# Kernel tuning notes

Measured on AMD Instinct MI355X. Metric: run time of the kernel, lower is better.

The kernel has to match this reference:

```python
"""One inference step (DEPTH layers) of a hybrid streaming encoder trunk.

Each layer (sandwich RMSNorm around every sub-layer):
  h = x + 0.5 * post1(SwiGLU_1(pre1(x)))                 macaron half-step FFN
  n = pre_mix(h); [z_a | x_b] = n @ w_in                  one combined input projection
  a = gMLP spatial gating over 128-position chunks       (4 head groups x 128 ch)
  b = S5 diagonal complex SSM + half-GLU                  (32 groups x 16 ch, P=64)
  h = h + post_mix(concat(norm(a), norm(b)) @ w_out)      one output projection
  y = h + 0.5 * post2(SwiGLU_2(pre2(h)))                 macaron half-step FFN

Inputs:
  x_prompt (BATCH, SEQ, D_MODEL): first SEQ frames of BATCH new streams.
  x_sample (DEC_BATCH, DEC_SEQ, D_MODEL): next frames of DEC_BATCH running streams
     (positions PAST_LEN..PAST_LEN+DEC_SEQ-1; PAST_LEN is a multiple of 128).
  state_ssm_re, state_ssm_im (DEPTH, DEC_BATCH, B_GROUPS, B_STATE): carried S5 state.
  followed by the per-layer weights (leading DEPTH axis).

Returns the tuple
  (y_prompt (BATCH, SEQ, D_MODEL),
   y_sample (DEC_BATCH, DEC_SEQ, D_MODEL),
   state_ssm_re_prompt (DEPTH, BATCH, B_GROUPS, B_STATE),
   state_ssm_im_prompt (DEPTH, BATCH, B_GROUPS, B_STATE),
   state_ssm_re_sample (DEPTH, DEC_BATCH, B_GROUPS, B_STATE),
   state_ssm_im_sample (DEPTH, DEC_BATCH, B_GROUPS, B_STATE),
   state_gmlp_v_sample (DEPTH, DEC_BATCH, DEC_SEQ, A_WIDTH))
The prompt leaves no gMLP rows (SEQ ends on a 128-chunk boundary); the sample
frames open a new 128-chunk, so their normalised v rows are the new gMLP state.
"""
import math
import jax, jax.numpy as jnp
from jax import lax

D_MODEL = 1024
BATCH = 2
SEQ = 16384
DEPTH = 1
DEC_BATCH = 8
DEC_SEQ = 16

CHUNK = 64
D_FF = 2816
A_WIDTH = 512
A_HEADS = 4
A_HEAD_DIM = A_WIDTH // A_HEADS
A_CHUNK = 128
B_WIDTH = 512
B_GROUP = 16
B_GROUPS = B_WIDTH // B_GROUP
B_STATE = 64
D_MIX = A_WIDTH + B_WIDTH
D_IN = 2 * A_WIDTH + B_WIDTH
EPS = 1e-6
DT_MIN = 1e-3
DT_MAX = 1e-1


def _rmsnorm(x, g):
    xf = x.astype(jnp.float32)
    y = xf * lax.rsqrt(jnp.mean(xf * xf, axis=-1, keepdims=True) + EPS)
    return (y * g.astype(jnp.float32)).astype(x.dtype)


def _swiglu(x, w_gate, w_up, w_down):
    return (jax.nn.silu(x @ w_gate) * (x @ w_up)) @ w_down


def _gmlp_mixer(z, g_v, w_s, b_s):
    bsz, length, _ = z.shape
    z = jax.nn.gelu(z)
    u, v = jnp.split(z, 2, axis=-1)
    v = _rmsnorm(v.reshape(bsz, length, A_HEADS, A_HEAD_DIM), g_v.reshape(A_HEADS, A_HEAD_DIM))
    c = min(length, A_CHUNK)
    mask = jnp.tril(jnp.ones((c, c), dtype=bool))
    ws = jnp.where(mask, w_s[:, :c, :c], 0)
    vc = v.reshape(bsz, length // c, c, A_HEADS, A_HEAD_DIM)
    s = jnp.einsum('hts,bnshd->bnthd', ws, vc) + b_s[:, :c].T[None, None, :, :, None]
    out = u * s.reshape(bsz, length, A_WIDTH)
    return out, v.reshape(bsz, length, A_WIDTH)


def _s5_mixer(xb, s0, lam_re, lam_im, log_dt, b_re, b_im, c_re, c_im, d_skip, w_glu, b_glu):
    bsz, length, _ = xb.shape
    f32 = jnp.float32
    lam = lax.complex(lam_re.astype(f32), lam_im.astype(f32))
    dt = jnp.exp(log_dt.astype(f32))[:, None]
    lam_bar = jnp.exp(lam * dt)
    b_bar = ((lam_bar - 1.0) / lam)[:, :, None] * lax.complex(b_re.astype(f32), b_im.astype(f32))
    c_mat = lax.complex(c_re.astype(f32), c_im.astype(f32))
    u = xb.astype(f32).reshape(bsz, length, B_GROUPS, B_GROUP)
    bu = jnp.einsum('gpn,blgn->blgp', b_bar, u.astype(jnp.complex64))
    bu = bu.at[:, 0].add(lam_bar[None] * s0)
    a = jnp.broadcast_to(lam_bar, bu.shape)

    def combine(left, right):
        a_l, b_l = left
        a_r, b_r = right
        return a_l * a_r, a_r * b_l + b_r

    _, states = lax.associative_scan(combine, (a, bu), axis=1)
    y = jnp.einsum('gnp,blgp->blgn', c_mat, states).real + d_skip.astype(f32).reshape(B_GROUPS, B_GROUP) * u
    y = jax.nn.gelu(y.reshape(bsz, length, B_WIDTH))
    y = y * jax.nn.sigmoid(y @ w_glu.astype(f32) + b_glu.astype(f32))
    return y.astype(xb.dtype), states[:, -1]


def _layer(x, s0, g_ffn1_pre, w_ffn1_gate, w_ffn1_up, w_ffn1_down, g_ffn1_post,
           g_mix_pre, w_in, gmlp_g_v, gmlp_w_s, gmlp_b_s,
           s5_lam_re, s5_lam_im, s5_log_dt, s5_b_re, s5_b_im, s5_c_re, s5_c_im, s5_d,
           s5_w_glu, s5_b_glu, g_a_out, g_b_out, w_out, g_mix_post,
           g_ffn2_pre, w_ffn2_gate, w_ffn2_up, w_ffn2_down, g_ffn2_post):
    h = x + 0.5 * _rmsnorm(_swiglu(_rmsnorm(x, g_ffn1_pre), w_ffn1_gate, w_ffn1_up, w_ffn1_down), g_ffn1_post)
    proj = _rmsnorm(h, g_mix_pre) @ w_in
    a_out, v_rows = _gmlp_mixer(proj[..., :2 * A_WIDTH], gmlp_g_v, gmlp_w_s, gmlp_b_s)
    b_out, s_last = _s5_mixer(proj[..., 2 * A_WIDTH:], s0, s5_lam_re, s5_lam_im, s5_log_dt,
                              s5_b_re, s5_b_im, s5_c_re, s5_c_im, s5_d, s5_w_glu, s5_b_glu)
    mixed = jnp.concatenate([_rmsnorm(a_out, g_a_out), _rmsnorm(b_out, g_b_out)], axis=-1) @ w_out
    h = h + _rmsnorm(mixed, g_mix_post)
    h = h + 0.5 * _rmsnorm(_swiglu(_rmsnorm(h, g_ffn2_pre), w_ffn2_gate, w_ffn2_up, w_ffn2_down), g_ffn2_post)
    return h, v_rows, s_last


def setup_inputs(seed: int = 0) -> dict:
    key = jax.random.key(seed)
    ks = iter(jax.random.split(key, 64))
    f32 = jnp.float32

    def nrm(shape, scale):
        return scale * jax.random.normal(next(ks), shape, f32)

    def gain(n):
        return 1.0 + nrm((DEPTH, n), 0.02)

    L = DEPTH
    inp = {}
    inp['x_prompt'] = nrm((BATCH, SEQ, D_MODEL), 1.0)
    inp['x_sample'] = nrm((DEC_BATCH, DEC_SEQ, D_MODEL), 1.0)
    inp['state_ssm_re'] = nrm((L, DEC_BATCH, B_GROUPS, B_STATE), 0.1)
    inp['state_ssm_im'] = nrm((L, DEC_BATCH, B_GROUPS, B_STATE), 0.1)
    inp['g_ffn1_pre'] = gain(D_MODEL)
    inp['w_ffn1_gate'] = nrm((L, D_MODEL, D_FF), D_MODEL ** -0.5)
    inp['w_ffn1_up'] = nrm((L, D_MODEL, D_FF), D_MODEL ** -0.5)
    inp['w_ffn1_down'] = nrm((L, D_FF, D_MODEL), D_FF ** -0.5)
    inp['g_ffn1_post'] = gain(D_MODEL)
    inp['g_mix_pre'] = gain(D_MODEL)
    inp['w_in'] = nrm((L, D_MODEL, D_IN), D_MODEL ** -0.5)
    inp['gmlp_g_v'] = gain(A_WIDTH)
    inp['gmlp_w_s'] = nrm((L, A_HEADS, A_CHUNK, A_CHUNK), A_CHUNK ** -0.5)
    inp['gmlp_b_s'] = 1.0 + nrm((L, A_HEADS, A_CHUNK), 0.02)
    inp['s5_lam_re'] = -0.5 + nrm((L, B_GROUPS, B_STATE), 0.01)
    inp['s5_lam_im'] = jnp.pi * jnp.arange(B_STATE, dtype=f32) + nrm((L, B_GROUPS, B_STATE), 0.01)
    inp['s5_log_dt'] = jax.random.uniform(next(ks), (L, B_GROUPS), f32, math.log(DT_MIN), math.log(DT_MAX))
    inp['s5_b_re'] = nrm((L, B_GROUPS, B_STATE, B_GROUP), (2.0 * B_GROUP) ** -0.5)
    inp['s5_b_im'] = nrm((L, B_GROUPS, B_STATE, B_GROUP), (2.0 * B_GROUP) ** -0.5)
    inp['s5_c_re'] = nrm((L, B_GROUPS, B_GROUP, B_STATE), (2.0 * B_STATE) ** -0.5)
    inp['s5_c_im'] = nrm((L, B_GROUPS, B_GROUP, B_STATE), (2.0 * B_STATE) ** -0.5)
    inp['s5_d'] = nrm((L, B_WIDTH), 1.0)
    inp['s5_w_glu'] = nrm((L, B_WIDTH, B_WIDTH), B_WIDTH ** -0.5)
    inp['s5_b_glu'] = nrm((L, B_WIDTH), 0.02)
    inp['g_a_out'] = gain(A_WIDTH)
    inp['g_b_out'] = gain(B_WIDTH)
    inp['w_out'] = nrm((L, D_MIX, D_MODEL), D_MIX ** -0.5)
    inp['g_mix_post'] = gain(D_MODEL)
    inp['g_ffn2_pre'] = gain(D_MODEL)
    inp['w_ffn2_gate'] = nrm((L, D_MODEL, D_FF), D_MODEL ** -0.5)
    inp['w_ffn2_up'] = nrm((L, D_MODEL, D_FF), D_MODEL ** -0.5)
    inp['w_ffn2_down'] = nrm((L, D_FF, D_MODEL), D_FF ** -0.5)
    inp['g_ffn2_post'] = gain(D_MODEL)
    return inp


def reference(x_prompt, x_sample, state_ssm_re, state_ssm_im,
              g_ffn1_pre, w_ffn1_gate, w_ffn1_up, w_ffn1_down, g_ffn1_post,
              g_mix_pre, w_in, gmlp_g_v, gmlp_w_s, gmlp_b_s,
              s5_lam_re, s5_lam_im, s5_log_dt, s5_b_re, s5_b_im, s5_c_re, s5_c_im, s5_d,
              s5_w_glu, s5_b_glu, g_a_out, g_b_out, w_out, g_mix_post,
              g_ffn2_pre, w_ffn2_gate, w_ffn2_up, w_ffn2_down, g_ffn2_post):
    if x_sample.shape[1] > CHUNK:
        raise ValueError('a later-chunk request holds at most CHUNK frames')
    weights = (g_ffn1_pre, w_ffn1_gate, w_ffn1_up, w_ffn1_down, g_ffn1_post,
               g_mix_pre, w_in, gmlp_g_v, gmlp_w_s, gmlp_b_s,
               s5_lam_re, s5_lam_im, s5_log_dt, s5_b_re, s5_b_im, s5_c_re, s5_c_im, s5_d,
               s5_w_glu, s5_b_glu, g_a_out, g_b_out, w_out, g_mix_post,
               g_ffn2_pre, w_ffn2_gate, w_ffn2_up, w_ffn2_down, g_ffn2_post)
    y_p, y_s = x_prompt, x_sample
    fin_p_list, fin_s_list, v_s_list = [], [], []
    for l in range(DEPTH):
        lw = [w[l] for w in weights]
        s0_p = jnp.zeros((x_prompt.shape[0], B_GROUPS, B_STATE), jnp.complex64)
        s0_s = lax.complex(state_ssm_re[l].astype(jnp.float32), state_ssm_im[l].astype(jnp.float32))
        y_p, _, fin_p = _layer(y_p, s0_p, *lw)
        y_s, v_s, fin_s = _layer(y_s, s0_s, *lw)
        fin_p_list.append(fin_p)
        fin_s_list.append(fin_s)
        v_s_list.append(v_s)
    fin_p = jnp.stack(fin_p_list)
    fin_s = jnp.stack(fin_s_list)
    sdt = state_ssm_re.dtype
    state_ssm_re_prompt = fin_p.real.astype(sdt)
    state_ssm_im_prompt = fin_p.imag.astype(sdt)
    state_ssm_re_sample = fin_s.real.astype(sdt)
    state_ssm_im_sample = fin_s.imag.astype(sdt)
    state_gmlp_v_sample = jnp.stack(v_s_list)
    return (y_p, y_s, state_ssm_re_prompt, state_ssm_im_prompt, state_ssm_re_sample, state_ssm_im_sample, state_gmlp_v_sample)
```

## Files before the change

### kernel.hip

```cpp
#include <hip/hip_runtime.h>
#include <hip/hip_cooperative_groups.h>
#include <cstdio>
#include <cstdint>
namespace cg = cooperative_groups;
__device__ __forceinline__ int fresh_tid() { int t = (int)threadIdx.x; asm volatile("" : "+v"(t)); return t; }
namespace pg8 {
#define PG8_LAS __attribute__((address_space(3)))
typedef unsigned short bf16_t;
typedef short bf16x8 __attribute__((ext_vector_type(8)));
typedef float f32x4 __attribute__((ext_vector_type(4)));
typedef unsigned u32x4 __attribute__((ext_vector_type(4)));
constexpr int BM = 256, BK = 64, HALF = 128, HTB = HALF * BK * 2  , STAGE_BYTES = 8 * HTB, NXCD = 8, WGM = 8;

__host__ __device__ __forceinline__ int lds_byte(int r, int c) { const int st = (r >> 4) * 2 + (c >> 5), rr = r & 15, cc = c & 31, ob = rr * 64 + cc * 2; return st * 1024 + (ob ^ (((ob >> 9) & 1) << 5)); }
__host__ __device__ __forceinline__ void stage_rc(int b, int& R, int& C) { const int st = b / 1024, sb = b % 1024, swz = sb ^ (((sb >> 9) & 1) << 5); R = (st >> 1) * 16 + swz / 64; C = (st & 1) * 32 + (swz % 64) / 2; }
__host__ __device__ __forceinline__ int perm32(int rho) { const int n = rho >> 4, i = rho & 15; return 8 * (i >> 2) + 4 * n + (i & 3); }

struct Unit { int pm, pn; };
struct Gemm { const bf16_t* A; const bf16_t* Bt; int M, N, K; };

struct StaticOrder {
    int nM, nN, nwg, G, c;
    __host__ __device__ void init(int M, int N, int G_, int c_) { nM = M / BM; nN = N / BM; nwg = nM * nN; G = G_; c = c_; }
    __host__ __device__ bool next(int i, Unit& u) const {
// ... 165 lines not shown
#pragma unroll
                    for (int n = 0; n < 2; ++n) acc[a][b][m][n] = (f32x4){0.f, 0.f, 0.f, 0.f};
        cur = nxt; cA = nA; cB = nB; ++ui;
        if constexpr (ALIGN_EPI) { if (wr == 1) PG8_BAR; }
    }
    PG8_WAIT_V(0);
    if constexpr (!ALIGN_EPI) { if (wr == 0) PG8_BAR; }
    PG8_BAR;
    if constexpr (Epi::AFTER_DRAIN) { E.fused(acc, cur, wr, wc, fr, fq, lds, wid, lane); S.done(cur); }
#undef PG8_SA
#undef PG8_SB
#undef PG8_STAGE
#undef PG8_LDA
#undef PG8_LDB
#undef PG8_MMA
#undef PG8_WAIT_V
#undef PG8_WAIT_L
#undef PG8_BAR
#undef PG8_SCHED
}
}

constexpr int DM = 1024, SEQ = 16384, NBATCH = 2, MPROMPT = NBATCH * SEQ, DEC_B = 8, DEC_S = 16;
constexpr int M = MPROMPT + DEC_B * DEC_S;
constexpr int MPAD = 33024;
constexpr int DFF = 2816, DIN = 1536, AW = 512, BWD = 512, NG = 32, NP = 64, GN = 16;
constexpr int NTILE = M / 128;
constexpr float EPS = 1e-6f;
constexpr int NWAVES = 8, NTHREADS = 512;

constexpr size_t MiB = 1u << 20;
constexpr size_t WS_WGU1 = 1 * MiB, WS_WD1 = 12 * MiB, WS_WIN = 18 * MiB, WS_WGLU = 21 * MiB, WS_WOUT = 22 * MiB, WS_WGU2 = 24 * MiB, WS_WD2 = 35 * MiB;
constexpr size_t WS_WEFF = 41 * MiB, WS_BB = 42 * MiB, WS_CM = 42 * MiB + 131072, WS_LAM = 42 * MiB + 262144, WS_E = 43 * MiB;
constexpr size_t WS_XN = 48 * MiB, WS_D = 113 * MiB, WS_H = 178 * MiB, WS_Z = 178 * MiB, WS_YB = 275 * MiB, WS_MIX = 356 * MiB, WS_END = 421 * MiB;
static_assert(WS_XN + (size_t)MPAD * DM * 2 <= WS_D && WS_D + (size_t)MPAD * DM * 2 <= WS_H && WS_H + (size_t)MPAD * DFF * 2 <= WS_MIX, "ws map");
static_assert(WS_Z + (size_t)MPAD * DIN * 2 <= WS_YB && WS_YB + (size_t)MPAD * BWD * 2 <= WS_H + (size_t)MPAD * DFF * 2 && WS_MIX + (size_t)MPAD * DM * 2 <= WS_END, "ws map 2");
static_assert(WS_E + (size_t)NTILE * NG * NP * 8 <= WS_XN, "ws map 3");

constexpr size_t OFF_Y = 0, OFF_SRE_P = (size_t)M * DM, OFF_SIM_P = OFF_SRE_P + NBATCH * NG * NP, OFF_SRE_S = OFF_SIM_P + NBATCH * NG * NP,
                 OFF_SIM_S = OFF_SRE_S + DEC_B * NG * NP, OFF_V_S = OFF_SIM_S + DEC_B * NG * NP;

constexpr int GEMM_LDS = 131072;
constexpr int S5_ROW = 132;
constexpr int S5_WAVE_BYTES = 32 * S5_ROW * 4;
constexpr int VT_STRIDE = 136;
constexpr int LDS_BYTES = 147456;
static_assert(NWAVES * S5_WAVE_BYTES <= LDS_BYTES && 128 * VT_STRIDE * 2 + 4096 <= LDS_BYTES, "lds map");

#define LAS __attribute__((address_space(3)))
typedef unsigned short bf16;
typedef float v4f __attribute__((ext_vector_type(4)));
typedef float v2f __attribute__((ext_vector_type(2)));
typedef float v16f __attribute__((ext_vector_type(16)));
typedef unsigned v4u __attribute__((ext_vector_type(4)));
typedef unsigned v2u __attribute__((ext_vector_type(2)));
typedef short bfx8 __attribute__((ext_vector_type(8)));
#define LDS_FENCE() asm volatile("s_waitcnt lgkmcnt(0)" ::: "memory")

using pg8::cvt_pk_bf16; using pg8::bf_lo; using pg8::bf_hi; using pg8::gelu_t;

__device__ __forceinline__ float wave_sum(float v) {
#pragma unroll
    for (int o = 1; o < 64; o <<= 1) v += __shfl_xor(v, o);
    return v;
}
__device__ __forceinline__ bf16 f2bf(float f) { return (bf16)(cvt_pk_bf16(f, 0.f) & 0xffffu); }


__device__ __forceinline__ double dexp(double x) {
    const double y = x * (1.0 / 256.0); double t = 1.0;
#pragma unroll
    for (int i = 12; i >= 1; --i) t = 1.0 + t * y / (double)i;
#pragma unroll
    for (int i = 0; i < 8; ++i) t = t * t;
    return t;
}
__device__ __forceinline__ void dsincos(double x, double& s, double& c) {
    const double twopi = 6.283185307179586476925286766559;
    const double k = rint(x / twopi); const double r = x - k * twopi, r2 = r * r;
    double ts = r, tc = 1.0; s = r; c = 1.0;
#pragma unroll
    for (int i = 1; i <= 15; ++i) { tc = -tc * r2 / (double)((2 * i - 1) * (2 * i)); ts = -ts * r2 / (double)((2 * i) * (2 * i + 1)); c += tc; s += ts; }
}

typedef const float* cfp_t;
typedef __attribute__((address_space(4))) cfp_t const* kin_t;
__device__ __forceinline__ const float* karg_in(int i) {
    auto k = __builtin_amdgcn_kernarg_segment_ptr();
    asm volatile("" : "+s"(k));
    return ((kin_t)k)[i];
}
struct Ctx {
    __device__ __forceinline__ const float* in(int i) const { return karg_in(i); }
    __device__ __forceinline__ float* out() const { return (float*)karg_in(33); }
    __device__ __forceinline__ unsigned char* ws() const { return (unsigned char*)karg_in(34); }
#define WSP(name, T, off) __device__ __forceinline__ T* name() const { return (T*)(ws() + (off)); }
    WSP(Wgu1, bf16, WS_WGU1) WSP(Wd1, bf16, WS_WD1) WSP(Win, bf16, WS_WIN) WSP(Wglu, bf16, WS_WGLU) WSP(Wout, bf16, WS_WOUT) WSP(Wgu2, bf16, WS_WGU2) WSP(Wd2, bf16, WS_WD2)
    WSP(Weff, bf16, WS_WEFF) WSP(BB, bf16, WS_BB) WSP(CM, bf16, WS_CM) WSP(XN, bf16, WS_XN) WSP(D, bf16, WS_D) WSP(H, bf16, WS_H) WSP(Z, bf16, WS_Z) WSP(YB, bf16, WS_YB) WSP(MIX, bf16, WS_MIX)
    WSP(LAM, float, WS_LAM) WSP(E, float, WS_E)
// ... 56 lines not shown
    o.z = cvt_pk_bf16(v[4] * r * g1.x, v[5] * r * g1.y); o.w = cvt_pk_bf16(v[6] * r * g1.z, v[7] * r * g1.w);
    *(v4u*)(row + 8 * lane) = o;
}

__device__ __forceinline__ void p0_prologue(const Ctx& C, LAS unsigned char* lds, int wave, int lane, int tid) {
    LAS float* scr = (LAS float*)(lds + wave * 16384);
    const int gw = blockIdx.x * NWAVES + wave, NGW = gridDim.x * NWAVES;
    constexpr int I_GU = (DM / 64) * (DFF / 32), I_D = (DFF / 64) * (DM / 32), I_IN = (DM / 64) * (DIN / 32), I_GLU = (BWD / 64) * (BWD / 32), I_OUT = (DM / 64) * (DM / 32);
    constexpr int NITEMS = 4 * I_GU + 2 * I_D + I_IN + I_GLU + I_OUT;
    for (int it = gw; it < NITEMS; it += NGW) {
        int r = it;
        if (r < I_GU) { p0_matrix_item(C.in(5), DM, DFF, C.Wgu1(), 1, r, scr, lane); continue; } r -= I_GU;
        if (r < I_GU) { p0_matrix_item(C.in(6), DM, DFF, C.Wgu1(), 2, r, scr, lane); continue; } r -= I_GU;
        if (r < I_GU) { p0_matrix_item(C.in(29), DM, DFF, C.Wgu2(), 1, r, scr, lane); continue; } r -= I_GU;
        if (r < I_GU) { p0_matrix_item(C.in(30), DM, DFF, C.Wgu2(), 2, r, scr, lane); continue; } r -= I_GU;
        if (r < I_D) { p0_matrix_item(C.in(7), DFF, DM, C.Wd1(), 0, r, scr, lane); continue; } r -= I_D;
        if (r < I_D) { p0_matrix_item(C.in(31), DFF, DM, C.Wd2(), 0, r, scr, lane); continue; } r -= I_D;
        if (r < I_IN) { p0_matrix_item(C.in(10), DM, DIN, C.Win(), 0, r, scr, lane); continue; } r -= I_IN;
        if (r < I_GLU) { p0_matrix_item(C.in(22), BWD, BWD, C.Wglu(), 0, r, scr, lane); continue; } r -= I_GLU;
        p0_matrix_item(C.in(26), DM, DM, C.Wout(), 0, r, scr, lane);
    }
    for (int m = gw; m < M; m += NGW) row_xn(xrow_ptr(C, m), C.in(4), C.XN() + (size_t)m * DM, lane);
    const int gt = blockIdx.x * NTHREADS + tid, NGT = gridDim.x * NTHREADS;
    for (int idx = gt; idx < NG * NP; idx += NGT) {
        const int g = idx / NP, p = idx % NP;
        const double lr = (double)C.in(14)[idx], li = (double)C.in(15)[idx], dt = dexp((double)C.in(16)[g]);
        double s1, c1, s8, c8; dsincos(li * dt, s1, c1); dsincos(li * dt * 128.0, s8, c8);
        const double er = dexp(lr * dt), lbr = er * c1, lbi = er * s1;
        const double e8 = dexp(lr * dt * 128.0), l8r = e8 * c8, l8i = e8 * s8;
        C.LAM()[0 * 2048 + idx] = (float)lbr; C.LAM()[1 * 2048 + idx] = (float)lbi; C.LAM()[2 * 2048 + idx] = (float)l8r; C.LAM()[3 * 2048 + idx] = (float)l8i;
        const double a = lbr - 1.0, b = lbi, den = lr * lr + li * li, cr = (a * lr + b * li) / den, ci = (b * lr - a * li) / den;
        for (int n = 0; n < GN; ++n) {
            const double br = (double)C.in(17)[(size_t)idx * GN + n], bi = (double)C.in(18)[(size_t)idx * GN + n];
            C.BB()[((size_t)g * 128 + p) * GN + n] = f2bf((float)(cr * br - ci * bi));
            C.BB()[((size_t)g * 128 + 64 + p) * GN + n] = f2bf((float)(cr * bi + ci * br));
            C.CM()[((size_t)g * GN + n) * 128 + p] = f2bf(C.in(19)[((size_t)g * GN + n) * NP + p]);
            C.CM()[((size_t)g * GN + n) * 128 + 64 + p] = f2bf(-C.in(20)[((size_t)g * GN + n) * NP + p]);
        }
    }
    for (int idx = gt; idx < 2 * 4 * 128 * 128; idx += NGT) {
        const int s = idx & 127, t = (idx >> 7) & 127, h = (idx >> 14) & 3, mode = idx >> 16;
        float v;
        if (mode == 0) v = (s <= t) ? C.in(12)[((size_t)h * 128 + t) * 128 + s] : 0.f;
        else v = ((s >> 4) == (t >> 4) && (s & 15) <= (t & 15)) ? C.in(12)[((size_t)h * 128 + (t & 15)) * 128 + (s & 15)] : 0.f;
        C.Weff()[idx] = f2bf(v);
    }
}

template <bool PASS2>
__device__ __forceinline__ void s5_tile(const Ctx& C, int T, LAS unsigned char* lds, int wave, int lane) {
    const bool sample = (T == NTILE - 1);
    const int r0 = T * 128;
    LAS float* BU = (LAS float*)(lds + wave * S5_WAVE_BYTES);
    const int tl = lane & 31, hh = lane >> 5, fr = lane & 15, kq = lane >> 4;
    for (int gi = 0; gi < 4; ++gi) {
        const int g = wave * 4 + gi;
        const float lr = C.LAM()[0 * 2048 + g * 64 + lane], li = C.LAM()[1 * 2048 + g * 64 + lane];
        bfx8 bb[4];
#pragma unroll
        for (int cb = 0; cb < 4; ++cb) bb[cb] = *(const bfx8*)(C.BB() + ((size_t)(g * 128 + cb * 32 + tl)) * GN + 8 * hh);
        float sr = 0.f, si = 0.f;
        bfx8 cm[4]; float dsk = 0.f;
        if (PASS2) {
#pragma unroll
            for (int ks = 0; ks < 4; ++ks) cm[ks] = *(const bfx8*)(C.CM() + ((size_t)(g * GN + fr)) * 128 + 32 * ks + 8 * kq);
            dsk = C.in(21)[16 * g + fr];
            if (!sample) {
                const int k = T & 127, tb = T - k;
                const float l8r = C.LAM()[2 * 2048 + g * 64 + lane], l8i = C.LAM()[3 * 2048 + g * 64 + lane];
                const v2f* Ep = (const v2f*)C.E() + ((size_t)tb * NG + g) * NP + lane;
#pragma unroll 8
                for (int j = 0; j < k; ++j) { const v2f e = Ep[(size_t)j * NG * NP]; const float nr = fmaf(l8r, sr, fmaf(-l8i, si, e.x)), ni = fmaf(l8r, si, fmaf(l8i, sr, e.y)); sr = nr; si = ni; }
            }
        }
        for (int sb = 0; sb < 4; ++sb) {
            const int rb0 = r0 + 32 * sb;
            const bf16* zcol = C.Z() + (size_t)1024 + 16 * g;
            const bfx8 a = *(const bfx8*)(zcol + (size_t)(rb0 + tl) * DIN + 8 * hh);
#pragma unroll
            for (int cb = 0; cb < 4; ++cb) {
                v16f acc;
#pragma unroll
                for (int r = 0; r < 16; ++r) acc[r] = 0.f;
                acc = __builtin_amdgcn_mfma_f32_32x32x16_bf16(a, bb[cb], acc, 0, 0, 0);
#pragma unroll
                for (int r = 0; r < 16; ++r) BU[((r & 3) + 8 * (r >> 2) + 4 * hh) * S5_ROW + cb * 32 + tl] = acc[r];
            }
            LDS_FENCE();
#pragma unroll 4
            for (int t = 0; t < 32; ++t) {
                if (sample && (t & 15) == 0) { const int seq = 2 * sb + (t >> 4); sr = C.in(2)[((size_t)seq * NG + g) * NP + lane]; si = C.in(3)[((size_t)seq * NG + g) * NP + lane]; }
                const float re = BU[t * S5_ROW + lane], im = BU[t * S5_ROW + 64 + lane];
                const float nr = fmaf(lr, sr, fmaf(-li, si, re)), ni = fmaf(lr, si, fmaf(li, sr, im));
                sr = nr; si = ni;
                if (PASS2) {
                    const unsigned w = cvt_pk_bf16(sr, si);
                    LAS bf16* srow = (LAS bf16*)(BU + t * S5_ROW);
                    srow[lane] = (bf16)(w & 0xffffu); srow[64 + lane] = (bf16)(w >> 16);
                    if (sample && (t & 15) == 15) { const int seq = 2 * sb + (t >> 4);
                        C.out()[OFF_SRE_S + ((size_t)seq * NG + g) * NP + lane] = sr; C.out()[OFF_SIM_S + ((size_t)seq * NG + g) * NP + lane] = si; }
                }
            }
            LDS_FENCE();
            if (PASS2) {
#pragma unroll
                for (int rb = 0; rb < 2; ++rb) {
                    v4f acc = (v4f){0.f, 0.f, 0.f, 0.f};
#pragma unroll
                    for (int ks = 0; ks < 4; ++ks) {
                        const bfx8 sa = *(const LAS bfx8*)((const LAS unsigned char*)BU + (16 * rb + fr) * (S5_ROW * 4) + (32 * ks + 8 * kq) * 2);
                        acc = __builtin_amdgcn_mfma_f32_16x16x32_bf16(sa, cm[ks], acc, 0, 0, 0);
                    }
#pragma unroll
                    for (int r = 0; r < 4; ++r) {
                        const int row = rb0 + 16 * rb + 4 * kq + r;
                        const float u = __uint_as_float((unsigned)zcol[(size_t)row * DIN + fr] << 16);
                        C.YB()[(size_t)row * BWD + 16 * g + fr] = f2bf(gelu_t(acc[r] + dsk * u));
                    }
                }
                LDS_FENCE();
            }
        }
        if (!PASS2) { v2f* Ep = (v2f*)C.E() + ((size_t)T * NG + g) * NP + lane; *Ep = (v2f){sr, si}; }
        else if (!sample && (T & 127) == 127) { const int b = T >> 7;
            C.out()[OFF_SRE_P + ((size_t)b * NG + g) * NP + lane] = sr; C.out()[OFF_SIM_P + ((size_t)b * NG + g) * NP + lane] = si; }
    }
}

__device__ __forceinline__ void gmlp_tile(const Ctx& C, int T, LAS unsigned char* lds, int wave, int lane, int tid) {
    const int mode = (T == NTILE - 1) ? 1 : 0;
    const int r0 = T * 128;
    LAS bf16* VT = (LAS bf16*)lds;
    LAS float* SSQ = (LAS float*)(lds + 128 * VT_STRIDE * 2);
    const int tb = wave & 3, dh = wave >> 2, tl = lane & 31, hh = lane >> 5;
    const int t = 32 * tb + tl;
    unsigned outp[4][2][8]; float ssq = 0.f;
    const bf16* zt = C.Z() + (size_t)(r0 + t) * DIN;
#pragma unroll
    for (int h = 0; h < 4; ++h) {
        __syncthreads();
        {
            const int row = tid >> 2, q = tid & 3;
            const bf16* src = C.Z() + (size_t)(r0 + row) * DIN + 512 + h * 128 + q * 32;
            float v[32]; float s = 0.f;
#pragma unroll
            for (int i = 0; i < 4; ++i) { const v4u w = *(const v4u*)(src + 8 * i);
                v[8 * i + 0] = bf_lo(w.x); v[8 * i + 1] = bf_hi(w.x); v[8 * i + 2] = bf_lo(w.y); v[8 * i + 3] = bf_hi(w.y);
                v[8 * i + 4] = bf_lo(w.z); v[8 * i + 5] = bf_hi(w.z); v[8 * i + 6] = bf_lo(w.w); v[8 * i + 7] = bf_hi(w.w); }
#pragma unroll
            for (int i = 0; i < 32; ++i) s += v[i] * v[i];
            s += __shfl_xor(s, 1); s += __shfl_xor(s, 2);
            const float r = rsqrtf(s * (1.f / 128.f) + EPS);
            const float* gv = C.in(11) + h * 128 + q * 32;
#pragma unroll
            for (int i = 0; i < 32; ++i) { v[i] = v[i] * r * gv[i]; VT[(q * 32 + i) * VT_STRIDE + row] = f2bf(v[i]); }
            if (mode) { float* ov = C.out() + OFF_V_S + (size_t)row * AW + h * 128 + q * 32;
#pragma unroll
                for (int i = 0; i < 8; ++i) *(v4f*)(ov + 4 * i) = (v4f){v[4 * i], v[4 * i + 1], v[4 * i + 2], v[4 * i + 3]}; }
        }
        __syncthreads();
        bfx8 wf[8];
        const bf16* wrow = C.Weff() + ((size_t)(mode * 4 + h) * 128 + t) * 128 + 8 * hh;
#pragma unroll
        for (int ks = 0; ks < 8; ++ks) wf[ks] = *(const bfx8*)(wrow + 16 * ks);
        const float bias = C.in(13)[h * 128 + (mode ? (t & 15) : t)];
#pragma unroll
        for (int dbi = 0; dbi < 2; ++dbi) {
            const int db = 2 * dh + dbi;
            v16f acc;
#pragma unroll
            for (int r = 0; r < 16; ++r) acc[r] = 0.f;
#pragma unroll
            for (int ks = 0; ks < 8; ++ks) {
                const bfx8 va = *(const LAS bfx8*)(VT + (32 * db + tl) * VT_STRIDE + 16 * ks + 8 * hh);
                acc = __builtin_amdgcn_mfma_f32_32x32x16_bf16(va, wf[ks], acc, 0, 0, 0);
            }
#pragma unroll
            for (int rg = 0; rg < 4; ++rg) {
                const int d0 = 32 * db + 8 * rg + 4 * hh;
                const v2u uw = *(const v2u*)(zt + h * 128 + d0);
                const float o0 = bf_lo(uw.x) * (acc[4 * rg + 0] + bias), o1 = bf_hi(uw.x) * (acc[4 * rg + 1] + bias);
                const float o2 = bf_lo(uw.y) * (acc[4 * rg + 2] + bias), o3 = bf_hi(uw.y) * (acc[4 * rg + 3] + bias);
                ssq += (o0 * o0 + o1 * o1) + (o2 * o2 + o3 * o3);
                outp[h][dbi][2 * rg] = cvt_pk_bf16(o0, o1); outp[h][dbi][2 * rg + 1] = cvt_pk_bf16(o2, o3);
            }
        }
    }
    ssq += __shfl_xor(ssq, 32);
    if (hh == 0) SSQ[t * 2 + dh] = ssq;
    __syncthreads();
    const float rstd = rsqrtf((SSQ[t * 2] + SSQ[t * 2 + 1]) * (1.f / 512.f) + EPS);
    bf16* orow = C.MIX() + (size_t)(r0 + t) * DM;
#pragma unroll
    for (int h = 0; h < 4; ++h)
#pragma unroll
        for (int dbi = 0; dbi < 2; ++dbi)
#pragma unroll
            for (int rg = 0; rg < 4; ++rg) {
                const int c = h * 128 + 32 * (2 * dh + dbi) + 8 * rg + 4 * hh;
                const v4f ga = *(const v4f*)(C.in(24) + c);
                const unsigned w0 = outp[h][dbi][2 * rg], w1 = outp[h][dbi][2 * rg + 1];
                v2u o; o.x = cvt_pk_bf16(bf_lo(w0) * rstd * ga.x, bf_hi(w0) * rstd * ga.y); o.y = cvt_pk_bf16(bf_lo(w1) * rstd * ga.z, bf_hi(w1) * rstd * ga.w);
                *(v2u*)(orow + c) = o;
            }
    __syncthreads();
}

#define FTID const int ftid_ = fresh_tid()
#define TID (ftid_)
#define LANE (ftid_ & 63)
#define WAVE (__builtin_amdgcn_readfirstlane(ftid_ >> 6))
#define GSZ ((int)gridDim.x)
#define BX ((int)blockIdx.x)
#define GWV (BX * NWAVES + WAVE)
#define NGWV (GSZ * NWAVES)


constexpr size_t WS_CTL = 0, CTL_ZERO_BYTES = 16384;
constexpr int MISC_OFF = LDS_BYTES - 64;
#define XB_TMO      128
#define XB_XCNT(j)  (256  + 64 * (j))
#define XB_XSUB(j)  (1280 + 64 * (j))
#define XB_XGEN(j)  (2304 + 64 * (j))
#define XB_TOP      3328
#define XB_TOPGEN   3392
#define XCD_BAR_WORDS 3456
#define XB_SPIN_CAP (1u << 18)

__device__ __forceinline__ unsigned xb_ld(unsigned* p)              { return __hip_atomic_load(p, __ATOMIC_RELAXED, __HIP_MEMORY_SCOPE_AGENT); }
__device__ __forceinline__ unsigned xb_add(unsigned* p, unsigned v) { return __hip_atomic_fetch_add(p, v, __ATOMIC_RELAXED, __HIP_MEMORY_SCOPE_AGENT); }
__device__ __forceinline__ unsigned xb_xcc_id() { return (unsigned)__builtin_amdgcn_s_getreg((3 << 11) | 20) & 0xFu; }
#define XB_SPIN(cond, bar) do { unsigned _sp = 0; while (cond) { __builtin_amdgcn_s_sleep(1); \
    if ((++_sp & 255u) == 0u) { if (xb_ld(&(bar)[XB_TMO])) break; if (_sp > XB_SPIN_CAP) { atomicAdd(&(bar)[XB_TMO], 1u); break; } } } } while (0)

struct XcdBarrier {
    unsigned* bar; unsigned x;
    volatile LAS unsigned* st;
};

__device__ __forceinline__ XcdBarrier xcd_barrier_post(unsigned* bar, volatile LAS unsigned* st) {
    XcdBarrier b; b.bar = bar; b.x = xb_xcc_id(); b.st = st;
    if (threadIdx.x == 0) (void)xb_add(&bar[XB_XCNT(b.x)], 1u);
    return b;
}
__device__ __forceinline__ void xcd_barrier_complete(unsigned* bar, unsigned x, unsigned& nloc, unsigned& nx) {
    const unsigned G = gridDim.x * gridDim.y * gridDim.z;
    unsigned sum, cnt, mine, sp = 0u;
    for (;;) {
        sum = 0u; cnt = 0u; mine = 0u;
#pragma unroll
// ... 82 lines not shown
#endif
#ifndef PH_LO
#define PH_LO 0
#endif
#ifndef PH_HI
#define PH_HI 14
#endif

__global__ void __launch_bounds__(NTHREADS, 2) fwd_kernel(Args args) {
    extern __shared__ __attribute__((aligned(16))) unsigned char lds_raw[];
    cg::grid_group grid = cg::this_grid();
    LAS unsigned char* lds = (LAS unsigned char*)lds_raw;
    Ctx C;
    if (threadIdx.x < 16) ((volatile LAS unsigned*)(lds + MISC_OFF))[threadIdx.x] = 0u;
    __syncthreads();
    (void)xcd_barrier_post((unsigned*)(C.ws() + WS_CTL), (volatile LAS unsigned*)(lds + MISC_OFF));
#define XBAR() do { XcdBarrier b_; b_.bar = (unsigned*)(C.ws() + WS_CTL); b_.x = xb_xcc_id(); b_.st = (volatile LAS unsigned*)(lds + MISC_OFF); xcd_barrier(b_); } while (0)
    { FTID; p0_prologue(C, lds, WAVE, LANE, TID); }
    grid.sync();
    { pg8::Gemm g{C.XN(), C.Wgu1(), MPROMPT, 2 * DFF, DM}; pg8::StaticOrder S; S.init(MPROMPT, 2 * DFF, GSZ, BX); pg8::EpiSwiglu E{C.H(), DFF};
      pg8::gemm_phase<pg8::EpiSwiglu, pg8::StaticOrder, true, true>(lds, g, S, E); }
    small_gemm<3>(lds, C.XN() + (size_t)MPROMPT * DM, C.Wgu1(), DFF, DM, C.H() + (size_t)MPROMPT * DFF, DFF, 0, nullptr, nullptr, 0);
    XBAR();
    { pg8::Gemm g{C.H(), C.Wd1(), MPROMPT, DM, DFF}; pg8::StaticOrder S; S.init(MPROMPT, DM, GSZ, BX); pg8::EpiBf16<0> E{C.D(), DM, 0, nullptr, nullptr, 0};
      pg8::gemm_phase<pg8::EpiBf16<0>, pg8::StaticOrder, true, true>(lds, g, S, E); }
    small_gemm<0>(lds, C.H() + (size_t)MPROMPT * DFF, C.Wd1(), DM, DFF, C.D() + (size_t)MPROMPT * DM, DM, 0, nullptr, nullptr, 0);
    XBAR();
    { FTID; for (int m = GWV; m < M; m += NGWV) row_res(xrow_ptr(C, m), C.D() + (size_t)m * DM, C.in(8), 0.5f, C.out() + (size_t)m * DM, C.in(9), C.XN() + (size_t)m * DM, LANE); }
    XBAR();
    { pg8::Gemm g{C.XN(), C.Win(), MPROMPT, DIN, DM}; pg8::StaticOrder S; S.init(MPROMPT, DIN, GSZ, BX); pg8::EpiBf16<1> E{C.Z(), DIN, 2 * AW, nullptr, nullptr, 0};
      pg8::gemm_phase<pg8::EpiBf16<1>, pg8::StaticOrder, true, true>(lds, g, S, E); }
    small_gemm<1>(lds, C.XN() + (size_t)MPROMPT * DM, C.Win(), DIN, DM, C.Z() + (size_t)MPROMPT * DIN, DIN, 2 * AW, nullptr, nullptr, 0);
    XBAR();
    { FTID; for (int T = BX; T < NTILE; T += GSZ) {
        if (T < NTILE - 1) s5_tile<false>(C, T, lds, WAVE, LANE);
        gmlp_tile(C, T, lds, WAVE, LANE, TID);
    } }
    XBAR();
    { FTID; for (int T = BX; T < NTILE; T += GSZ) s5_tile<true>(C, T, lds, WAVE, LANE); }
    XBAR();
    { pg8::Gemm g{C.YB(), C.Wglu(), MPROMPT, BWD, BWD}; pg8::StaticOrder S; S.init(MPROMPT, BWD, GSZ, BX); pg8::EpiBf16<2> E{C.MIX() + AW, DM, 0, C.in(23), C.YB(), BWD};
      pg8::gemm_phase<pg8::EpiBf16<2>, pg8::StaticOrder, true, true>(lds, g, S, E); }
    small_gemm<2>(lds, C.YB() + (size_t)MPROMPT * BWD, C.Wglu(), BWD, BWD, C.MIX() + (size_t)MPROMPT * DM + AW, DM, 0, C.in(23), C.YB() + (size_t)MPROMPT * BWD, BWD);
    XBAR();
    { FTID; for (int m = GWV; m < M; m += NGWV) row_norm512(C.MIX() + (size_t)m * DM + AW, C.in(25), LANE); }
    XBAR();
    { pg8::Gemm g{C.MIX(), C.Wout(), MPROMPT, DM, DM}; pg8::StaticOrder S; S.init(MPROMPT, DM, GSZ, BX); pg8::EpiBf16<0> E{C.D(), DM, 0, nullptr, nullptr, 0};
      pg8::gemm_phase<pg8::EpiBf16<0>, pg8::StaticOrder, true, true>(lds, g, S, E); }
    small_gemm<0>(lds, C.MIX() + (size_t)MPROMPT * DM, C.Wout(), DM, DM, C.D() + (size_t)MPROMPT * DM, DM, 0, nullptr, nullptr, 0);
    XBAR();
    { FTID; for (int m = GWV; m < M; m += NGWV) row_res(C.out() + (size_t)m * DM, C.D() + (size_t)m * DM, C.in(27), 1.0f, C.out() + (size_t)m * DM, C.in(28), C.XN() + (size_t)m * DM, LANE); }
    XBAR();
    { pg8::Gemm g{C.XN(), C.Wgu2(), MPROMPT, 2 * DFF, DM}; pg8::StaticOrder S; S.init(MPROMPT, 2 * DFF, GSZ, BX); pg8::EpiSwiglu E{C.H(), DFF};
      pg8::gemm_phase<pg8::EpiSwiglu, pg8::StaticOrder, true, true>(lds, g, S, E); }
    small_gemm<3>(lds, C.XN() + (size_t)MPROMPT * DM, C.Wgu2(), DFF, DM, C.H() + (size_t)MPROMPT * DFF, DFF, 0, nullptr, nullptr, 0);
    XBAR();
    { pg8::Gemm g{C.H(), C.Wd2(), MPROMPT, DM, DFF}; pg8::StaticOrder S; S.init(MPROMPT, DM, GSZ, BX); pg8::EpiBf16<0> E{C.D(), DM, 0, nullptr, nullptr, 0};
      pg8::gemm_phase<pg8::EpiBf16<0>, pg8::StaticOrder, true, true>(lds, g, S, E); }
    small_gemm<0>(lds, C.H() + (size_t)MPROMPT * DFF, C.Wd2(), DM, DFF, C.D() + (size_t)MPROMPT * DM, DM, 0, nullptr, nullptr, 0);
    XBAR();
    { FTID; for (int m = GWV; m < M; m += NGWV) row_res(C.out() + (size_t)m * DM, C.D() + (size_t)m * DM, C.in(32), 0.5f, C.out() + (size_t)m * DM, nullptr, nullptr, LANE); }
}

extern "C" void kernel_launch(void* const* d_in, const int* in_sizes, int n_in, void* d_out, int out_size, void* d_ws, size_t ws_size, hipStream_t stream) {
    static int grid = 0;
    if (grid == 0) {
        if (n_in != 33 || ws_size < WS_END) { fprintf(stderr, "kernel_launch: unexpected n_in %d / ws %zu\n", n_in, ws_size); grid = -1; return; }
        int dev = 0, cus = 0, per_cu = 0;
        hipGetDevice(&dev);
        hipDeviceGetAttribute(&cus, hipDeviceAttributeMultiprocessorCount, dev);
        hipFuncSetAttribute((const void*)fwd_kernel, hipFuncAttributeMaxDynamicSharedMemorySize, LDS_BYTES);
        hipOccupancyMaxActiveBlocksPerMultiprocessor(&per_cu, (const void*)fwd_kernel, NTHREADS, LDS_BYTES);
// ... 13 lines not shown
```

Baseline: 1.876 ms.

## Restructure S5 scan tiles: precompute carry-in, interleave re/im, stage via LDS, split sample tile

Restructures the S5 scan phase. The carry-in state recurrence over previous tiles is computed once per wave for all four groups, with loads batched, and staged through a new workspace buffer instead of being recomputed serially per group. The B/C matrices are stored with real and imaginary parts interleaved, so the scan reads v2f pairs held in registers. Z inputs are prefetched into registers, and the YB output goes through an LDS staging area for coalesced 16-byte stores. The sample tile is split across four blocks by sub-block, with its gMLP moved to block 0; the gMLP tile also prefetches its v rows, weights and u values ahead of the barriers. This adds register pressure and more layout complexity.

```diff
diff --git a/kernel.hip b/kernel.hip
--- a/kernel.hip
+++ b/kernel.hip
@@ -221,9 +221,9 @@
 constexpr size_t MiB = 1u << 20;
 constexpr size_t WS_WGU1 = 1 * MiB, WS_WD1 = 12 * MiB, WS_WIN = 18 * MiB, WS_WGLU = 21 * MiB, WS_WOUT = 22 * MiB, WS_WGU2 = 24 * MiB, WS_WD2 = 35 * MiB;
 constexpr size_t WS_WEFF = 41 * MiB, WS_BB = 42 * MiB, WS_CM = 42 * MiB + 131072, WS_LAM = 42 * MiB + 262144, WS_E = 43 * MiB;
-constexpr size_t WS_XN = 48 * MiB, WS_D = 113 * MiB, WS_H = 178 * MiB, WS_Z = 178 * MiB, WS_YB = 275 * MiB, WS_MIX = 356 * MiB, WS_END = 421 * MiB;
+constexpr size_t WS_XN = 48 * MiB, WS_D = 113 * MiB, WS_H = 178 * MiB, WS_Z = 178 * MiB, WS_YB = 275 * MiB, WS_MIX = 356 * MiB, WS_CR = 421 * MiB, WS_END = 426 * MiB;
 static_assert(WS_XN + (size_t)MPAD * DM * 2 <= WS_D && WS_D + (size_t)MPAD * DM * 2 <= WS_H && WS_H + (size_t)MPAD * DFF * 2 <= WS_MIX, "ws map");
-static_assert(WS_Z + (size_t)MPAD * DIN * 2 <= WS_YB && WS_YB + (size_t)MPAD * BWD * 2 <= WS_H + (size_t)MPAD * DFF * 2 && WS_MIX + (size_t)MPAD * DM * 2 <= WS_END, "ws map 2");
+static_assert(WS_Z + (size_t)MPAD * DIN * 2 <= WS_YB && WS_YB + (size_t)MPAD * BWD * 2 <= WS_H + (size_t)MPAD * DFF * 2 && WS_MIX + (size_t)MPAD * DM * 2 <= WS_CR && WS_CR + (size_t)NTILE * NG * NP * 8 <= WS_END, "ws map 2");
 static_assert(WS_E + (size_t)NTILE * NG * NP * 8 <= WS_XN, "ws map 3");
 
 constexpr size_t OFF_Y = 0, OFF_SRE_P = (size_t)M * DM, OFF_SIM_P = OFF_SRE_P + NBATCH * NG * NP, OFF_SRE_S = OFF_SIM_P + NBATCH * NG * NP,
@@ -234,7 +234,7 @@
 constexpr int S5_WAVE_BYTES = 32 * S5_ROW * 4;
 constexpr int VT_STRIDE = 136;
 constexpr int LDS_BYTES = 147456;
-static_assert(NWAVES * S5_WAVE_BYTES <= LDS_BYTES && 128 * VT_STRIDE * 2 + 4096 <= LDS_BYTES, "lds map");
+static_assert(NWAVES * (S5_WAVE_BYTES + 1024) <= LDS_BYTES - 64 && 128 * VT_STRIDE * 2 + 4096 <= LDS_BYTES - 64, "lds map");
 
 #define LAS __attribute__((address_space(3)))
 typedef unsigned short bf16;
@@ -253,7 +253,8 @@
     for (int o = 1; o < 64; o <<= 1) v += __shfl_xor(v, o);
     return v;
 }
-__device__ __forceinline__ bf16 f2bf(float f) { return (bf16)(cvt_pk_bf16(f, 0.f) & 0xffffu); }
+__device__ __forceinline__ unsigned cvt_pk_nv(float lo, float hi) { unsigned r; asm("v_cvt_pk_bf16_f32 %0, %1, %2" : "=v"(r) : "v"(lo), "v"(hi)); return r; }
+__device__ __forceinline__ bf16 f2bf(float f) { return (bf16)(cvt_pk_nv(f, 0.f) & 0xffffu); }
 
 
 __device__ __forceinline__ double dexp(double x) {
@@ -376,10 +377,10 @@
         const double a = lbr - 1.0, b = lbi, den = lr * lr + li * li, cr = (a * lr + b * li) / den, ci = (b * lr - a * li) / den;
         for (int n = 0; n < GN; ++n) {
             const double br = (double)C.in(17)[(size_t)idx * GN + n], bi = (double)C.in(18)[(size_t)idx * GN + n];
-            C.BB()[((size_t)g * 128 + p) * GN + n] = f2bf((float)(cr * br - ci * bi));
-            C.BB()[((size_t)g * 128 + 64 + p) * GN + n] = f2bf((float)(cr * bi + ci * br));
-            C.CM()[((size_t)g * GN + n) * 128 + p] = f2bf(C.in(19)[((size_t)g * GN + n) * NP + p]);
-            C.CM()[((size_t)g * GN + n) * 128 + 64 + p] = f2bf(-C.in(20)[((size_t)g * GN + n) * NP + p]);
+            C.BB()[((size_t)g * 128 + 2 * p) * GN + n] = f2bf((float)(cr * br - ci * bi));
+            C.BB()[((size_t)g * 128 + 2 * p + 1) * GN + n] = f2bf((float)(cr * bi + ci * br));
+            C.CM()[((size_t)g * GN + n) * 128 + 2 * p] = f2bf(C.in(19)[((size_t)g * GN + n) * NP + p]);
+            C.CM()[((size_t)g * GN + n) * 128 + 2 * p + 1] = f2bf(-C.in(20)[((size_t)g * GN + n) * NP + p]);
         }
     }
     for (int idx = gt; idx < 2 * 4 * 128 * 128; idx += NGT) {
@@ -392,14 +393,42 @@
 }
 
 template <bool PASS2>
-__device__ __forceinline__ void s5_tile(const Ctx& C, int T, LAS unsigned char* lds, int wave, int lane) {
+__device__ __forceinline__ void s5_tile(const Ctx& C, int T, int sb_lo, int sb_hi, LAS unsigned char* lds, int wave, int lane) {
     const bool sample = (T == NTILE - 1);
     const int r0 = T * 128;
     LAS float* BU = (LAS float*)(lds + wave * S5_WAVE_BYTES);
+    LAS bf16* UL = (LAS bf16*)(lds + NWAVES * S5_WAVE_BYTES + wave * 1024);
+    float* CR = (float*)(C.ws() + WS_CR) + ((size_t)T * NG + wave * 4) * NP * 2;
     const int tl = lane & 31, hh = lane >> 5, fr = lane & 15, kq = lane >> 4;
+    const float* LAM = C.LAM();
+    const bf16* Zb = C.Z() + (size_t)1024 + 64 * wave;
+    if (PASS2 && !sample) {
+        const int k = T & 127, tb = T - k;
+        float cr[4], ci[4], l8r[4], l8i[4];
+#pragma unroll
+        for (int gi = 0; gi < 4; ++gi) { cr[gi] = 0.f; ci[gi] = 0.f; l8r[gi] = LAM[2 * 2048 + (wave * 4 + gi) * 64 + lane]; l8i[gi] = LAM[3 * 2048 + (wave * 4 + gi) * 64 + lane]; }
+        const v2f* Ep = (const v2f*)C.E() + ((size_t)tb * NG + wave * 4) * NP + lane;
+        const int nb = (k + 15) >> 4, j0 = k - 16 * nb;
+        for (int jb = 0; jb < nb; ++jb) {
+#pragma unroll
+            for (int u = 0; u < 16; ++u) {
+                const int j = j0 + 16 * jb + u; const bool ok = j >= 0; const int jc = ok ? j : 0;
+#pragma unroll
+                for (int gi = 0; gi < 4; ++gi) { v2f e = Ep[(size_t)jc * NG * NP + gi * NP]; if (!ok) e = (v2f){0.f, 0.f};
+                    const float nr = fmaf(l8r[gi], cr[gi], fmaf(-l8i[gi], ci[gi], e.x)), ni = fmaf(l8r[gi], ci[gi], fmaf(l8i[gi], cr[gi], e.y)); cr[gi] = nr; ci[gi] = ni; }
+            }
+        }
+#pragma unroll
+        for (int gi = 0; gi < 4; ++gi) *(v2f*)(CR + (gi * 64 + lane) * 2) = (v2f){cr[gi], ci[gi]};
+        asm volatile("s_waitcnt vmcnt(0)" ::: "memory");
+    }
+    bfx8 ac[4], q1[4], q2[4], q3[4];
+#pragma unroll
+    for (int sb = 0; sb < 4; ++sb) { const bf16* zp = Zb + (size_t)(r0 + 32 * sb + tl) * DIN + 8 * hh;
+        ac[sb] = *(const bfx8*)(zp); q1[sb] = *(const bfx8*)(zp + 16); q2[sb] = *(const bfx8*)(zp + 32); q3[sb] = *(const bfx8*)(zp + 48); }
     for (int gi = 0; gi < 4; ++gi) {
         const int g = wave * 4 + gi;
-        const float lr = C.LAM()[0 * 2048 + g * 64 + lane], li = C.LAM()[1 * 2048 + g * 64 + lane];
+        const float lr = LAM[0 * 2048 + g * 64 + lane], li = LAM[1 * 2048 + g * 64 + lane];
         bfx8 bb[4];
 #pragma unroll
         for (int cb = 0; cb < 4; ++cb) bb[cb] = *(const bfx8*)(C.BB() + ((size_t)(g * 128 + cb * 32 + tl)) * GN + 8 * hh);
@@ -409,40 +438,43 @@
 #pragma unroll
             for (int ks = 0; ks < 4; ++ks) cm[ks] = *(const bfx8*)(C.CM() + ((size_t)(g * GN + fr)) * 128 + 32 * ks + 8 * kq);
             dsk = C.in(21)[16 * g + fr];
-            if (!sample) {
-                const int k = T & 127, tb = T - k;
-                const float l8r = C.LAM()[2 * 2048 + g * 64 + lane], l8i = C.LAM()[3 * 2048 + g * 64 + lane];
-                const v2f* Ep = (const v2f*)C.E() + ((size_t)tb * NG + g) * NP + lane;
-#pragma unroll 8
-                for (int j = 0; j < k; ++j) { const v2f e = Ep[(size_t)j * NG * NP]; const float nr = fmaf(l8r, sr, fmaf(-l8i, si, e.x)), ni = fmaf(l8r, si, fmaf(l8i, sr, e.y)); sr = nr; si = ni; }
-            }
-        }
+            if (!sample) { const v2f c0 = *(const v2f*)(CR + (gi * 64 + lane) * 2); sr = c0.x; si = c0.y; }
+        }
+#pragma unroll
         for (int sb = 0; sb < 4; ++sb) {
+            if (sb < sb_lo || sb >= sb_hi) continue;
             const int rb0 = r0 + 32 * sb;
-            const bf16* zcol = C.Z() + (size_t)1024 + 16 * g;
-            const bfx8 a = *(const bfx8*)(zcol + (size_t)(rb0 + tl) * DIN + 8 * hh);
+            const bfx8 a = ac[sb];
+            if (PASS2) *(LAS bfx8*)(UL + tl * 16 + 8 * hh) = a;
 #pragma unroll
             for (int cb = 0; cb < 4; ++cb) {
                 v16f acc;
 #pragma unroll
                 for (int r = 0; r < 16; ++r) acc[r] = 0.f;
-                acc = __builtin_amdgcn_mfma_f32_32x32x16_bf16(a, bb[cb], acc, 0, 0, 0);
-#pragma unroll
-                for (int r = 0; r < 16; ++r) BU[((r & 3) + 8 * (r >> 2) + 4 * hh) * S5_ROW + cb * 32 + tl] = acc[r];
+                acc = __builtin_amdgcn_mfma_f32_32x32x16_bf16(bb[cb], a, acc, 0, 0, 0);
+#pragma unroll
+                for (int rg = 0; rg < 4; ++rg) *(LAS v4f*)(BU + tl * S5_ROW + cb * 32 + 8 * rg + 4 * hh) = (v4f){acc[4 * rg], acc[4 * rg + 1], acc[4 * rg + 2], acc[4 * rg + 3]};
             }
             LDS_FENCE();
-#pragma unroll 4
-            for (int t = 0; t < 32; ++t) {
-                if (sample && (t & 15) == 0) { const int seq = 2 * sb + (t >> 4); sr = C.in(2)[((size_t)seq * NG + g) * NP + lane]; si = C.in(3)[((size_t)seq * NG + g) * NP + lane]; }
-                const float re = BU[t * S5_ROW + lane], im = BU[t * S5_ROW + 64 + lane];
-                const float nr = fmaf(lr, sr, fmaf(-li, si, re)), ni = fmaf(lr, si, fmaf(li, sr, im));
-                sr = nr; si = ni;
-                if (PASS2) {
-                    const unsigned w = cvt_pk_bf16(sr, si);
-                    LAS bf16* srow = (LAS bf16*)(BU + t * S5_ROW);
-                    srow[lane] = (bf16)(w & 0xffffu); srow[64 + lane] = (bf16)(w >> 16);
-                    if (sample && (t & 15) == 15) { const int seq = 2 * sb + (t >> 4);
-                        C.out()[OFF_SRE_S + ((size_t)seq * NG + g) * NP + lane] = sr; C.out()[OFF_SIM_S + ((size_t)seq * NG + g) * NP + lane] = si; }
+            {
+                v2f bu[32];
+#pragma unroll
+                for (int t = 0; t < 32; ++t) bu[t] = *(const LAS v2f*)(BU + t * S5_ROW + 2 * lane);
+                v2f s0a = (v2f){0.f, 0.f}, s0b = s0a;
+                if (sample) { const size_t o0 = ((size_t)(2 * sb) * NG + g) * NP + lane, o1 = o0 + (size_t)NG * NP;
+                    s0a = (v2f){C.in(2)[o0], C.in(3)[o0]}; s0b = (v2f){C.in(2)[o1], C.in(3)[o1]}; }
+                LDS_FENCE();
+#pragma unroll
+                for (int t = 0; t < 32; ++t) {
+                    if (sample && t == 0) { sr = s0a.x; si = s0a.y; }
+                    if (sample && t == 16) { sr = s0b.x; si = s0b.y; }
+                    const float nr = fmaf(lr, sr, fmaf(-li, si, bu[t].x)), ni = fmaf(lr, si, fmaf(li, sr, bu[t].y));
+                    sr = nr; si = ni;
+                    if (PASS2) {
+                        *(LAS unsigned*)(BU + t * S5_ROW + lane) = cvt_pk_nv(sr, si);
+                        if (sample && (t & 15) == 15) { const int seq = 2 * sb + (t >> 4);
+                            C.out()[OFF_SRE_S + ((size_t)seq * NG + g) * NP + lane] = sr; C.out()[OFF_SIM_S + ((size_t)seq * NG + g) * NP + lane] = si; }
+                    }
                 }
             }
             LDS_FENCE();
@@ -457,17 +489,22 @@
                     }
 #pragma unroll
                     for (int r = 0; r < 4; ++r) {
-                        const int row = rb0 + 16 * rb + 4 * kq + r;
-                        const float u = __uint_as_float((unsigned)zcol[(size_t)row * DIN + fr] << 16);
-                        C.YB()[(size_t)row * BWD + 16 * g + fr] = f2bf(gelu_t(acc[r] + dsk * u));
+                        LAS bf16* up = UL + (16 * rb + 4 * kq + r) * 16 + fr;
+                        const float u = __uint_as_float((unsigned)(*up) << 16);
+                        *up = f2bf(gelu_t(acc[r] + dsk * u));
                     }
                 }
                 LDS_FENCE();
+                const v4u yv = *(const LAS v4u*)(UL + lane * 8);
+                *(v4u*)(C.YB() + (size_t)(rb0 + (lane >> 1)) * BWD + 16 * g + 8 * (lane & 1)) = yv;
+                LDS_FENCE();
             }
         }
         if (!PASS2) { v2f* Ep = (v2f*)C.E() + ((size_t)T * NG + g) * NP + lane; *Ep = (v2f){sr, si}; }
         else if (!sample && (T & 127) == 127) { const int b = T >> 7;
             C.out()[OFF_SRE_P + ((size_t)b * NG + g) * NP + lane] = sr; C.out()[OFF_SIM_P + ((size_t)b * NG + g) * NP + lane] = si; }
+#pragma unroll
+        for (int sb = 0; sb < 4; ++sb) { ac[sb] = q1[sb]; q1[sb] = q2[sb]; q2[sb] = q3[sb]; }
     }
 }
 
@@ -480,17 +517,35 @@
     const int t = 32 * tb + tl;
     unsigned outp[4][2][8]; float ssq = 0.f;
     const bf16* zt = C.Z() + (size_t)(r0 + t) * DIN;
+    const int row = tid >> 2, q = tid & 3;
+    const bf16* vsrc = C.Z() + (size_t)(r0 + row) * DIN + 512 + q * 32;
+    const bf16* Weff = C.Weff();
+    v4u vraw[4];
+#pragma unroll
+    for (int i = 0; i < 4; ++i) vraw[i] = *(const v4u*)(vsrc + 8 * i);
 #pragma unroll
     for (int h = 0; h < 4; ++h) {
+        bfx8 wf[8];
+        const bf16* wrow = Weff + ((size_t)(mode * 4 + h) * 128 + t) * 128 + 8 * hh;
+#pragma unroll
+        for (int ks = 0; ks < 8; ++ks) wf[ks] = *(const bfx8*)(wrow + 16 * ks);
+        v2u uw[2][4];
+#pragma unroll
+        for (int dbi = 0; dbi < 2; ++dbi)
+#pragma unroll
+            for (int rg = 0; rg < 4; ++rg) uw[dbi][rg] = *(const v2u*)(zt + h * 128 + 32 * (2 * dh + dbi) + 8 * rg + 4 * hh);
+        const float bias = C.in(13)[h * 128 + (mode ? (t & 15) : t)];
         __syncthreads();
         {
-            const int row = tid >> 2, q = tid & 3;
-            const bf16* src = C.Z() + (size_t)(r0 + row) * DIN + 512 + h * 128 + q * 32;
             float v[32]; float s = 0.f;
 #pragma unroll
-            for (int i = 0; i < 4; ++i) { const v4u w = *(const v4u*)(src + 8 * i);
+            for (int i = 0; i < 4; ++i) { const v4u w = vraw[i];
                 v[8 * i + 0] = bf_lo(w.x); v[8 * i + 1] = bf_hi(w.x); v[8 * i + 2] = bf_lo(w.y); v[8 * i + 3] = bf_hi(w.y);
                 v[8 * i + 4] = bf_lo(w.z); v[8 * i + 5] = bf_hi(w.z); v[8 * i + 6] = bf_lo(w.w); v[8 * i + 7] = bf_hi(w.w); }
+            if (h < 3) {
+#pragma unroll
+                for (int i = 0; i < 4; ++i) vraw[i] = *(const v4u*)(vsrc + (h + 1) * 128 + 8 * i);
+            }
 #pragma unroll
             for (int i = 0; i < 32; ++i) s += v[i] * v[i];
             s += __shfl_xor(s, 1); s += __shfl_xor(s, 2);
@@ -503,11 +558,6 @@
                 for (int i = 0; i < 8; ++i) *(v4f*)(ov + 4 * i) = (v4f){v[4 * i], v[4 * i + 1], v[4 * i + 2], v[4 * i + 3]}; }
         }
         __syncthreads();
-        bfx8 wf[8];
-        const bf16* wrow = C.Weff() + ((size_t)(mode * 4 + h) * 128 + t) * 128 + 8 * hh;
-#pragma unroll
-        for (int ks = 0; ks < 8; ++ks) wf[ks] = *(const bfx8*)(wrow + 16 * ks);
-        const float bias = C.in(13)[h * 128 + (mode ? (t & 15) : t)];
 #pragma unroll
         for (int dbi = 0; dbi < 2; ++dbi) {
             const int db = 2 * dh + dbi;
@@ -521,10 +571,9 @@
             }
 #pragma unroll
             for (int rg = 0; rg < 4; ++rg) {
-                const int d0 = 32 * db + 8 * rg + 4 * hh;
-                const v2u uw = *(const v2u*)(zt + h * 128 + d0);
-                const float o0 = bf_lo(uw.x) * (acc[4 * rg + 0] + bias), o1 = bf_hi(uw.x) * (acc[4 * rg + 1] + bias);
-                const float o2 = bf_lo(uw.y) * (acc[4 * rg + 2] + bias), o3 = bf_hi(uw.y) * (acc[4 * rg + 3] + bias);
+                const v2u u2 = uw[dbi][rg];
+                const float o0 = bf_lo(u2.x) * (acc[4 * rg + 0] + bias), o1 = bf_hi(u2.x) * (acc[4 * rg + 1] + bias);
+                const float o2 = bf_lo(u2.y) * (acc[4 * rg + 2] + bias), o3 = bf_hi(u2.y) * (acc[4 * rg + 3] + bias);
                 ssq += (o0 * o0 + o1 * o1) + (o2 * o2 + o3 * o3);
                 outp[h][dbi][2 * rg] = cvt_pk_bf16(o0, o1); outp[h][dbi][2 * rg + 1] = cvt_pk_bf16(o2, o3);
             }
@@ -535,6 +584,7 @@
     __syncthreads();
     const float rstd = rsqrtf((SSQ[t * 2] + SSQ[t * 2 + 1]) * (1.f / 512.f) + EPS);
     bf16* orow = C.MIX() + (size_t)(r0 + t) * DM;
+    const float* gap = C.in(24);
 #pragma unroll
     for (int h = 0; h < 4; ++h)
 #pragma unroll
@@ -542,7 +592,7 @@
 #pragma unroll
             for (int rg = 0; rg < 4; ++rg) {
                 const int c = h * 128 + 32 * (2 * dh + dbi) + 8 * rg + 4 * hh;
-                const v4f ga = *(const v4f*)(C.in(24) + c);
+                const v4f ga = *(const v4f*)(gap + c);
                 const unsigned w0 = outp[h][dbi][2 * rg], w1 = outp[h][dbi][2 * rg + 1];
                 v2u o; o.x = cvt_pk_bf16(bf_lo(w0) * rstd * ga.x, bf_hi(w0) * rstd * ga.y); o.y = cvt_pk_bf16(bf_lo(w1) * rstd * ga.z, bf_hi(w1) * rstd * ga.w);
                 *(v2u*)(orow + c) = o;
@@ -558,8 +608,6 @@
 #define BX ((int)blockIdx.x)
 #define GWV (BX * NWAVES + WAVE)
 #define NGWV (GSZ * NWAVES)
-
-
 constexpr size_t WS_CTL = 0, CTL_ZERO_BYTES = 16384;
 constexpr int MISC_OFF = LDS_BYTES - 64;
 #define XB_TMO      128
@@ -708,12 +756,15 @@
       pg8::gemm_phase<pg8::EpiBf16<1>, pg8::StaticOrder, true, true>(lds, g, S, E); }
     small_gemm<1>(lds, C.XN() + (size_t)MPROMPT * DM, C.Win(), DIN, DM, C.Z() + (size_t)MPROMPT * DIN, DIN, 2 * AW, nullptr, nullptr, 0);
     XBAR();
-    { FTID; for (int T = BX; T < NTILE; T += GSZ) {
-        if (T < NTILE - 1) s5_tile<false>(C, T, lds, WAVE, LANE);
+    { FTID; for (int T = BX; T < NTILE - 1; T += GSZ) {
+        s5_tile<false>(C, T, 0, 4, lds, WAVE, LANE);
+        __syncthreads();
         gmlp_tile(C, T, lds, WAVE, LANE, TID);
     } }
     XBAR();
-    { FTID; for (int T = BX; T < NTILE; T += GSZ) s5_tile<true>(C, T, lds, WAVE, LANE); }
+    { FTID; for (int T = BX; T < NTILE - 1; T += GSZ) s5_tile<true>(C, T, 0, 4, lds, WAVE, LANE);
+      if (BX >= 1 && BX <= 4) s5_tile<true>(C, NTILE - 1, BX - 1, BX, lds, WAVE, LANE);
+      if (BX == 0) { __syncthreads(); gmlp_tile(C, NTILE - 1, lds, WAVE, LANE, TID); } }
     XBAR();
     { pg8::Gemm g{C.YB(), C.Wglu(), MPROMPT, BWD, BWD}; pg8::StaticOrder S; S.init(MPROMPT, BWD, GSZ, BX); pg8::EpiBf16<2> E{C.MIX() + AW, DM, 0, C.in(23), C.YB(), BWD};
       pg8::gemm_phase<pg8::EpiBf16<2>, pg8::StaticOrder, true, true>(lds, g, S, E); }
```

Result: faster. 1.759 ms (-6.2%).
